# Kernel tuning notes

Measured on AMD Instinct MI355X. Metric: run time of the kernel, lower is better.

The kernel has to match this reference:

```python
import jax, jax.numpy as jnp
from jax import lax
import numpy as np

D_MODEL = 1024
BATCH = 16
SEQ = 256
DEPTH = 4
DEC_BATCH = 4
DEC_SEQ = 1024
PAST_LEN = 256

GRID_W = 64
N_MIXERS = 3
N_MLA = (DEPTH + 2) // N_MIXERS
N_CONV = (DEPTH + 1) // N_MIXERS
N_SSD = DEPTH // N_MIXERS

MLA_HEADS = 16
QK_NOPE = 64
QK_ROPE = 32
QK_DIM = QK_NOPE + QK_ROPE
V_HEAD = 64
Q_LORA = 384
KV_LORA = 256
ROPE_AXIS = QK_ROPE // 2
ROPE_BASE = 10000.0
Q_BLOCK = 128

CONV_WIDTH = 31

SSD_INNER = 2 * D_MODEL
SSD_HEADDIM = 64
SSD_HEADS = SSD_INNER // SSD_HEADDIM
SSD_GROUPS = 4
SSD_STATE = 128
SSD_CONV = 5
SSD_CONV_DIM = SSD_INNER + 2 * SSD_GROUPS * SSD_STATE
SSD_IN_DIM = SSD_INNER + SSD_CONV_DIM + 2 * SSD_HEADS
CHUNK = 128

FFN_HIDDEN = ((8 * D_MODEL + 3 * 256 - 1) // (3 * 256)) * 256
EPS = 1e-6


def rmsnorm(x, g):
    x32 = x.astype(jnp.float32)
    y = x32 * lax.rsqrt(jnp.mean(x32 * x32, axis=-1, keepdims=True) + EPS)
    return (y * g.astype(jnp.float32)).astype(x.dtype)


def layernorm(x, g, b):
    x32 = x.astype(jnp.float32)
    xc = x32 - jnp.mean(x32, axis=-1, keepdims=True)
    y = xc * lax.rsqrt(jnp.mean(xc * xc, axis=-1, keepdims=True) + EPS)
    return (y * g.astype(jnp.float32) + b.astype(jnp.float32)).astype(x.dtype)


def adaln(cond, w, b):
    return jnp.split(jax.nn.silu(cond) @ w + b, 6, axis=-1)


def modulate(h, shift, scale):
    return h * (1 + scale) + shift


def swiglu(h, w_in, w_out):
    a, u = jnp.split(h @ w_in, 2, axis=-1)
    return (jax.nn.silu(a) * u) @ w_out


def axial_angles(n_tok):
    rows = n_tok // GRID_W
    row = jnp.repeat(jnp.arange(rows, dtype=jnp.float32), GRID_W)
    col = jnp.tile(jnp.arange(GRID_W, dtype=jnp.float32), rows)
    inv = ROPE_BASE ** (-jnp.arange(0, ROPE_AXIS, 2, dtype=jnp.float32) / ROPE_AXIS)
    return row[:, None] * inv, col[:, None] * inv


def rotate_half(x, ang):
    m = ang.shape[-1]
    cos = jnp.cos(ang)[:, None, :].astype(x.dtype)
    sin = jnp.sin(ang)[:, None, :].astype(x.dtype)
    x1, x2 = x[..., :m], x[..., m:]
    return jnp.concatenate([x1 * cos - x2 * sin, x2 * cos + x1 * sin], axis=-1)


def axial_rope(x, ang_r, ang_c):
    pe = x[..., QK_NOPE:]
    return jnp.concatenate([x[..., :QK_NOPE], rotate_half(pe[..., :ROPE_AXIS], ang_r),
                            rotate_half(pe[..., ROPE_AXIS:], ang_c)], axis=-1)


def attention(q, k, v):
    b, tq, h, dk = q.shape
    scale = dk ** -0.5
    qb = q.reshape(b, tq // Q_BLOCK, Q_BLOCK, h, dk).transpose(1, 0, 2, 3, 4)

    def block(qi):
        s = jnp.einsum('bqhd,bkhd->bhqk', qi, k).astype(jnp.float32) * scale
        p = jax.nn.softmax(s, axis=-1).astype(v.dtype)
        return jnp.einsum('bhqk,bkhd->bqhd', p, v)

    o = lax.map(block, qb)
    return o.transpose(1, 0, 2, 3, 4).reshape(b, tq, h, v.shape[-1])


def mla_queries(h, w_dq, g_q, w_uq, g_qn):
    b, t, _ = h.shape
    q = (rmsnorm(h @ w_dq, g_q) @ w_uq).reshape(b, t, MLA_HEADS, QK_DIM)
    return rmsnorm(q, g_qn)


def mla_kv_latent(h, w_dkv, g_kv):
    kv = h @ w_dkv
    return rmsnorm(kv[..., :KV_LORA], g_kv), kv[..., KV_LORA:]


def mla_keys_values(ckv, kpe, w_ukv, g_kn):
    b, s, _ = ckv.shape
    kv = (ckv @ w_ukv).reshape(b, s, MLA_HEADS, QK_NOPE + V_HEAD)
    k_pe = jnp.broadcast_to(kpe[:, :, None, :], (b, s, MLA_HEADS, QK_ROPE))
    k = jnp.concatenate([kv[..., :QK_NOPE], k_pe], axis=-1)
    return rmsnorm(k, g_kn), kv[..., QK_NOPE:]


def mla_output(q, k, v, w_o):
    b, t = q.shape[:2]
    return attention(q, k, v).reshape(b, t, MLA_HEADS * V_HEAD) @ w_o


def mla_context(h, w_dq, g_q, w_uq, w_dkv, g_kv, w_ukv, g_qn, g_kn, w_o):
    q = mla_queries(h, w_dq, g_q, w_uq, g_qn)
    ckv, kpe = mla_kv_latent(h, w_dkv, g_kv)
    k, v = mla_keys_values(ckv, kpe, w_ukv, g_kn)
    return mla_output(q, k, v, w_o), ckv, kpe


def mla_latent(h, ckv_ctx, kpe_ctx, ang_r, ang_c, w_dq, g_q, w_uq, w_dkv, g_kv, w_ukv, g_qn, g_kn, w_o):
    q = axial_rope(mla_queries(h, w_dq, g_q, w_uq, g_qn), ang_r, ang_c)
    ckv, kpe = mla_kv_latent(h, w_dkv, g_kv)
    k_l, v_l = mla_keys_values(ckv, kpe, w_ukv, g_kn)
    k_l = axial_rope(k_l, ang_r, ang_c)
    k_c, v_c = mla_keys_values(ckv_ctx, kpe_ctx, w_ukv, g_kn)
    k = jnp.concatenate([k_c, k_l], axis=1)
    v = jnp.concatenate([v_c, v_l], axis=1)
    return mla_output(q, k, v, w_o)


def depthwise_conv(x, w, b):
    pad = (w.shape[0] - 1) // 2
    y = lax.conv_general_dilated(x, w[:, None, :], window_strides=(1,), padding=[(pad, pad)],
                                 dimension_numbers=('NWC', 'WIO', 'NWC'),
                                 feature_group_count=x.shape[-1])
    return y + b


def conv_module(h, w_pw1, b_pw1, w_dw, b_dw, g_ln, b_ln, w_pw2, b_pw2):
    a, g = jnp.split(h @ w_pw1 + b_pw1, 2, axis=-1)
    u = a * jax.nn.sigmoid(g)
    u = jax.nn.silu(layernorm(depthwise_conv(u, w_dw, b_dw), g_ln, b_ln))
    return u @ w_pw2 + b_pw2


def ssd_scan(x, dt, a, bm, cm, d_skip, h0):
    f32 = jnp.float32
    b, L, H, P = x.shape
    G, N = bm.shape[-2:]
    R = H // G
    nc = L // CHUNK
    xr = x.astype(f32).reshape(b, nc, CHUNK, G, R, P)
    dtr = dt.reshape(b, nc, CHUNK, G, R)
    br = bm.astype(f32).reshape(b, nc, CHUNK, G, N)
    cr = cm.astype(f32).reshape(b, nc, CHUNK, G, N)
    a_cum = jnp.cumsum(dtr * a.reshape(G, R), axis=2)
    xdt = xr * dtr[..., None]
    ac = jnp.moveaxis(a_cum, 2, -1)
    seg = ac[..., :, None] - ac[..., None, :]
    lower = jnp.tril(jnp.ones((CHUNK, CHUNK), dtype=bool))
    lmat = jnp.exp(jnp.where(lower, seg, -jnp.inf))
    cb = jnp.einsum('bcign,bcjgn->bcgij', cr, br)
    y_diag = jnp.einsum('bcgrij,bcjgrp->bcigrp', cb[:, :, :, None] * lmat, xdt)
    decay_in = jnp.exp(a_cum[:, :, -1:] - a_cum)
    states = jnp.einsum('bcjgn,bcjgrp->bcgrpn', br, xdt * decay_in[..., None])
    chunk_decay = jnp.exp(a_cum[:, :, -1])

    def step(hc, inp):
        st, dec = inp
        return hc * dec[..., None, None] + st, hc

    h_fin, h_prev = lax.scan(step, h0.astype(f32).reshape(b, G, R, P, N),
                             (jnp.moveaxis(states, 1, 0), jnp.moveaxis(chunk_decay, 1, 0)))
    h_prev = jnp.moveaxis(h_prev, 0, 1)
    y_off = jnp.einsum('bcign,bcgrpn->bcigrp', cr, h_prev) * jnp.exp(a_cum)[..., None]
    y = y_diag + y_off + xr * d_skip.astype(f32).reshape(G, R)[..., None]
    return y.reshape(b, L, H, P).astype(x.dtype), h_fin.reshape(b, H, P, N).astype(x.dtype)


def ssd_mixer(h, h0, w_in, w_conv, b_conv, dt_bias, a_log, d_skip, g_norm, w_out):
    b, t, _ = h.shape
    zxbcdt = h @ w_in
    z = zxbcdt[..., :SSD_INNER]
    xbc = jax.nn.silu(depthwise_conv(zxbcdt[..., SSD_INNER:SSD_INNER + SSD_CONV_DIM], w_conv, b_conv))
    dt_raw = zxbcdt[..., SSD_INNER + SSD_CONV_DIM:].reshape(b, t, 2, SSD_HEADS).astype(jnp.float32)
    gn = SSD_GROUPS * SSD_STATE
    x = xbc[..., :SSD_INNER].reshape(b, t, SSD_HEADS, SSD_HEADDIM)
    bm = xbc[..., SSD_INNER:SSD_INNER + gn].reshape(b, t, SSD_GROUPS, SSD_STATE)
    cm = xbc[..., SSD_INNER + gn:].reshape(b, t, SSD_GROUPS, SSD_STATE)
    dt = jax.nn.softplus(dt_raw + dt_bias.astype(jnp.float32))
    a = -jnp.exp(a_log.astype(jnp.float32))
    flip = lambda u: jnp.flip(u, axis=1)
    y_f, s_f = ssd_scan(x, dt[:, :, 0], a[0], bm, cm, d_skip[0], h0[:, 0])
    y_b, s_b = ssd_scan(flip(x), flip(dt[:, :, 1]), a[1], flip(bm), flip(cm), d_skip[1], h0[:, 1])
    y = (y_f + flip(y_b)).reshape(b, t, SSD_INNER)
    yz = (y * jax.nn.silu(z)).reshape(b, t, SSD_GROUPS, SSD_INNER // SSD_GROUPS)
    y = rmsnorm(yz, g_norm.reshape(SSD_GROUPS, SSD_INNER // SSD_GROUPS)).reshape(b, t, SSD_INNER)
    return y @ w_out, jnp.stack([s_f, s_b], axis=1)


def setup_inputs(seed: int = 0) -> dict:
    key = jax.random.key(seed)
    ks = iter(jax.random.split(key, 48))
    f32 = jnp.float32
    D = D_MODEL

    def nrm(shape, scale=1.0):
        return jax.random.normal(next(ks), shape, f32) * scale

    def gain(shape):
        return 1.0 + nrm(shape, 0.05)

    dt0 = jnp.exp(jax.random.uniform(next(ks), (N_SSD, 2, SSD_HEADS), f32,
                                     minval=np.log(0.001), maxval=np.log(0.1)))
    return {
        'x_prompt': nrm((BATCH, SEQ, D)),
        'x_sample': nrm((DEC_BATCH, DEC_SEQ, D)),
        'cache_ckv': nrm((DEC_BATCH, N_MLA, PAST_LEN, KV_LORA)),
        'cache_kpe': nrm((DEC_BATCH, N_MLA, PAST_LEN, QK_ROPE)),
        'state_ssm': nrm((DEC_BATCH, N_SSD, 2, SSD_HEADS, SSD_HEADDIM, SSD_STATE), 0.1),
        'c': nrm((DEC_BATCH, D)),
        'c_ctx': nrm((D,)),
        'w_ada': nrm((DEPTH, D, 6 * D), 0.5 * D ** -0.5),
        'b_ada': nrm((DEPTH, 6 * D), 0.02),
        'g_norm1': gain((DEPTH, D)),
        'g_norm2': gain((DEPTH, D)),
        'mla_w_dq': nrm((N_MLA, D, Q_LORA), D ** -0.5),
        'mla_g_q': gain((N_MLA, Q_LORA)),
        'mla_w_uq': nrm((N_MLA, Q_LORA, MLA_HEADS * QK_DIM), Q_LORA ** -0.5),
        'mla_w_dkv': nrm((N_MLA, D, KV_LORA + QK_ROPE), D ** -0.5),
        'mla_g_kv': gain((N_MLA, KV_LORA)),
        'mla_w_ukv': nrm((N_MLA, KV_LORA, MLA_HEADS * (QK_NOPE + V_HEAD)), KV_LORA ** -0.5),
        'mla_g_qn': gain((N_MLA, QK_DIM)),
        'mla_g_kn': gain((N_MLA, QK_DIM)),
        'mla_w_o': nrm((N_MLA, MLA_HEADS * V_HEAD, D), (MLA_HEADS * V_HEAD) ** -0.5),
        'cv_w_pw1': nrm((N_CONV, D, 2 * D), D ** -0.5),
        'cv_b_pw1': nrm((N_CONV, 2 * D), 0.02),
        'cv_w_dw': nrm((N_CONV, CONV_WIDTH, D), CONV_WIDTH ** -0.5),
        'cv_b_dw': nrm((N_CONV, D), 0.02),
        'cv_g_ln': gain((N_CONV, D)),
# ... rest of the reference not shown
```

## Files before the change

### kernel.hip

```cpp
#include <hip/hip_runtime.h>
#include <cstdint>
#include <cstdio>

constexpr int DM = 1024, T = 8192, TP = 4096;
constexpr int NCTX = 1024;
constexpr int QL = 384, KVL = 256, ROPE = 32, NOPE = 64, QKD = 96, VH = 64, NH = 16;
constexpr int FFH = 2816;
constexpr int SSI = 2048, SSH = 32, SSP = 64, SSN = 128, SSG = 4, SSCD = 3072, SSIN = 5184;
constexpr float EPS = 1e-6f;
constexpr size_t OUT_YP = 0, OUT_CKV = 8388608, OUT_KPE = 10485760, OUT_SSM = 10747904;

__device__ __forceinline__ int cond_of_row(int r) { return r < TP ? 0 : 1 + ((r - TP) >> 10); }
__device__ __forceinline__ void row_pos(int r, int& t, int& L) { if (r < TP) { t = r & 255; L = 256; } else { t = (r - TP) & 1023; L = 1024; } }
__device__ __forceinline__ float softplus_f(float x) { return fmaxf(x, 0.f) + log1pf(expf(-fabsf(x))); }

__device__ __forceinline__ float rope_inv(int i) { return i == 0 ? 1.f : i == 1 ? 0.31622776601683794f : i == 2 ? 0.1f : i == 3 ? 0.031622776601683794f : i == 4 ? 0.01f : i == 5 ? 0.0031622776601683794f : i == 6 ? 0.001f : 0.00031622776601683794f; }

__device__ __forceinline__ int olane() { int l; asm volatile("v_mbcnt_lo_u32_b32 %0, -1, 0\n\tv_mbcnt_hi_u32_b32 %0, -1, %0" : "=v"(l)); return l; }
__device__ __forceinline__ int obid() { int b = blockIdx.x; asm volatile("" : "+s"(b)); return b; }
namespace pg8 {
#define PG8_LAS __attribute__((address_space(3)))
typedef unsigned short bf16_t;
typedef short bf16x8 __attribute__((ext_vector_type(8)));
typedef float f32x4 __attribute__((ext_vector_type(4)));
// ... 350 lines not shown
    if constexpr (!ALIGN_EPI) { if (wr == 0) PG8_BAR; }
    PG8_BAR;
    if constexpr (Epi::AFTER_DRAIN) { E.fused(acc, cur, wr, wc, fr, fq, lds, wid, lane); S.done(cur); }
#undef PG8_SA
#undef PG8_SB
#undef PG8_STAGE
#undef PG8_LDA
#undef PG8_LDB
#undef PG8_MMA
#undef PG8_WAIT_V
#undef PG8_WAIT_L
#undef PG8_BAR
#undef PG8_SCHED
}
}
constexpr int NWAVES = 8, NTHR = 512;
constexpr size_t MiB = 1u << 20;
constexpr size_t WS_CTL = 0, CTL_ZERO_BYTES = 1 * MiB;
constexpr size_t WS_MODS = 256 * 1024;
constexpr size_t WS_STAT = 768 * 1024;
constexpr size_t WS_SW = 372 * MiB, WS_GT = 374 * MiB;
constexpr size_t WS_ROPE = 1 * MiB;
constexpr size_t WS_W = 2 * MiB;
constexpr size_t W_MLA = WS_W, MLA_WB = 5898240;
constexpr size_t MW_CAT = 0, MW_UQ = 1572864, MW_UKV = 2752512, MW_O = 3801088;
constexpr size_t W_CV1 = WS_W + 2 * MLA_WB, W_CV2 = W_CV1 + 4 * MiB;
constexpr size_t W_SSI = W_CV2 + 2 * MiB, W_SSO = W_SSI + 11010048;
constexpr size_t W_FF = W_SSO + 4 * MiB, FF_WB = 17301504, FW_IN = 0, FW_OUT = 11534336;
static_assert(W_FF + 4 * FF_WB <= 102 * MiB, "weights region");
constexpr size_t WS_H = 102 * MiB;
constexpr size_t WS_CKV = 118 * MiB, CKV_B = (size_t)(T + NCTX) * KVL * 2;
constexpr size_t WS_AR = 128 * MiB;
constexpr size_t A_LAT = WS_AR, A_QN = A_LAT + 24 * MiB, A_QRAW = A_QN + 6 * MiB, A_KVRAW = A_QRAW + 24 * MiB, A_QB = A_KVRAW + 36 * MiB, A_KB = A_QB + 24 * MiB, A_AO = A_KB + 27 * MiB;
constexpr size_t A_U = WS_AR, A_V = A_U + 16 * MiB;
constexpr size_t A_Z = WS_AR, A_XPRE = A_Z + 32 * MiB, A_DTRAW = A_XPRE + 48 * MiB, A_XBC = A_DTRAW + 2 * MiB, A_DT = A_XBC + 48 * MiB, A_Y = A_DT + 2 * MiB, A_YN = A_XPRE, A_ACUM = A_Y + 64 * MiB;
constexpr size_t A_ACT = WS_AR + 200 * MiB;
static_assert(A_AO + 16 * MiB <= A_ACT && A_ACUM + 2 * MiB <= A_ACT && A_ACT + 44 * MiB <= 384 * MiB, "arena map");
constexpr int CW_BAR = 4096;
constexpr int LDS_BYTES = 163840, RING_BYTES = 131072, MISC_OFF = 163840 - 256, PTAB_OFF_C = MISC_OFF - 512;

#define GAS __attribute__((address_space(1)))
#define LAS __attribute__((address_space(3)))
typedef unsigned short bf16;
typedef unsigned v4u __attribute__((ext_vector_type(4)));
typedef unsigned v2u __attribute__((ext_vector_type(2)));
typedef float v4f __attribute__((ext_vector_type(4)));
typedef float v2f __attribute__((ext_vector_type(2)));
typedef GAS unsigned gu32;
#define LDS_WAIT() asm volatile("s_waitcnt lgkmcnt(0)" ::: "memory")
#define LDS_BARRIER() do { asm volatile("s_waitcnt lgkmcnt(0)" ::: "memory"); __builtin_amdgcn_s_barrier(); asm volatile("" ::: "memory"); } while (0)
#define VM_WAIT() asm volatile("s_waitcnt vmcnt(0)" ::: "memory")
__device__ __forceinline__ unsigned f2bf(float f) { unsigned u = __builtin_bit_cast(unsigned, f); return (u + 0x7fffu + ((u >> 16) & 1u)) >> 16; }
__device__ __forceinline__ unsigned pk2(float lo, float hi) { unsigned r; asm("v_cvt_pk_bf16_f32 %0, %1, %2" : "=v"(r) : "v"(lo), "v"(hi)); return r; }
__device__ __forceinline__ float bflo(unsigned u) { return __builtin_bit_cast(float, u << 16); }
__device__ __forceinline__ float bfhi(unsigned u) { return __builtin_bit_cast(float, u & 0xffff0000u); }
__device__ __forceinline__ float bf2f(bf16 b) { return __builtin_bit_cast(float, (unsigned)b << 16); }

#define XB_TMO      128
#define XB_XCNT(j)  (256  + 64 * (j))
#define XB_XSUB(j)  (1280 + 64 * (j))
#define XB_XGEN(j)  (2304 + 64 * (j))
#define XB_TOP      3328
#define XB_TOPGEN   3392
#define XCD_BAR_WORDS 3456
#define XB_SPIN_CAP (1u << 18)

__device__ __forceinline__ unsigned xb_ld(unsigned* p)              { return __hip_atomic_load(p, __ATOMIC_RELAXED, __HIP_MEMORY_SCOPE_AGENT); }
__device__ __forceinline__ unsigned xb_add(unsigned* p, unsigned v) { return __hip_atomic_fetch_add(p, v, __ATOMIC_RELAXED, __HIP_MEMORY_SCOPE_AGENT); }
__device__ __forceinline__ unsigned xb_xcc_id() { return (unsigned)__builtin_amdgcn_s_getreg((3 << 11) | 20) & 0xFu; }
#define XB_SPIN(cond, bar) do { unsigned _sp = 0; while (cond) { __builtin_amdgcn_s_sleep(1); \
    if ((++_sp & 255u) == 0u) { if (xb_ld(&(bar)[XB_TMO])) break; if (_sp > XB_SPIN_CAP) { atomicAdd(&(bar)[XB_TMO], 1u); break; } } } } while (0)

struct XcdBarrier {
    unsigned* bar; unsigned x;
    volatile LAS unsigned* st;
};

__device__ __forceinline__ XcdBarrier xcd_barrier_post(unsigned* bar, volatile LAS unsigned* st) {
    XcdBarrier b; b.bar = bar; b.x = xb_xcc_id(); b.st = st;
    if (threadIdx.x == 0) (void)xb_add(&bar[XB_XCNT(b.x)], 1u);
    return b;
}
__device__ __forceinline__ void xcd_barrier_complete(unsigned* bar, unsigned x, unsigned& nloc, unsigned& nx) {
    const unsigned G = gridDim.x * gridDim.y * gridDim.z;
    unsigned sum, cnt, mine, sp = 0u;
    for (;;) {
        sum = 0u; cnt = 0u; mine = 0u;
#pragma unroll
        for (unsigned j = 0; j < 16; ++j) { const unsigned c = xb_ld(&bar[XB_XCNT(j)]); sum += c; cnt += (c > 0u) ? 1u : 0u; mine = (j == x) ? c : mine; }
        if (sum == G) break;
        __builtin_amdgcn_s_sleep(1);
        if ((++sp & 255u) == 0u) { if (xb_ld(&bar[XB_TMO])) break; if (sp > XB_SPIN_CAP) { atomicAdd(&bar[XB_TMO], 1u); break; } }
    }
    nloc = mine > 0u ? mine : 1u; nx = cnt > 0u ? cnt : 1u;
}

__device__ __forceinline__ void xcd_barrier(const XcdBarrier& b) {
    asm volatile("s_waitcnt vmcnt(0)" ::: "memory");
    __syncthreads();
    if (threadIdx.x == 0) {
        unsigned* bar = b.bar;
        __builtin_amdgcn_s_waitcnt(0);
        unsigned nloc = b.st[0], nx = b.st[1];
        if (nloc == 0u) { xcd_barrier_complete(bar, b.x, nloc, nx); b.st[0] = nloc; b.st[1] = nx; }
        const unsigned old = xb_add(&bar[XB_XSUB(b.x)], 1u);
        const unsigned gen = old / nloc;
        if (old + 1u == (gen + 1u) * nloc) {
            __builtin_amdgcn_fence(__ATOMIC_RELEASE, "agent");
            asm volatile("s_waitcnt vmcnt(0)" ::: "memory");
            const unsigned og = xb_add(&bar[XB_TOP], 1u);
            const unsigned tg = og / nx;
            if (og + 1u == (tg + 1u) * nx) xb_add(&bar[XB_TOPGEN], 1u);
            else XB_SPIN(xb_ld(&bar[XB_TOPGEN]) == tg, bar);
            __builtin_amdgcn_fence(__ATOMIC_ACQUIRE, "agent");
            xb_add(&bar[XB_XGEN(b.x)], 1u);
            asm volatile("s_waitcnt vmcnt(0)" ::: "memory");
        } else {
            XB_SPIN(xb_ld(&bar[XB_XGEN(b.x)]) == gen, bar);
            __builtin_amdgcn_fence(__ATOMIC_ACQUIRE, "agent");
            asm volatile("s_waitcnt vmcnt(0)" ::: "memory");
        }
    }
    __syncthreads();
}

struct Frame {
    LAS unsigned char* lds; int tid, lane, wave, vcu, G, gw, NGW, bx;
    volatile LAS unsigned* PT;
};
constexpr int PT_OUT = 38, PT_WS = 39;
__device__ __forceinline__ const float* ldp(volatile LAS unsigned* PT, int k) {
    const unsigned lo = __builtin_amdgcn_readfirstlane(PT[2 * k]), hi = __builtin_amdgcn_readfirstlane(PT[2 * k + 1]);
    return (const float*)(((unsigned long long)hi << 32) | lo);
}
#define INP(k) ldp(F.PT, (k))
#define WSP ((unsigned char*)ldp(F.PT, PT_WS))
#define OUTP ((float*)ldp(F.PT, PT_OUT))
enum InIdx { I_XP = 0, I_XS, I_CCKV, I_CKPE, I_SSM, I_C, I_CCTX, I_WADA, I_BADA, I_GN1, I_GN2, I_WDQ, I_GQ, I_WUQ, I_WDKV, I_GKV, I_WUKV, I_GQN, I_GKN, I_WO,
             I_CVW1, I_CVB1, I_CVWD, I_CVBD, I_CVGL, I_CVBL, I_CVW2, I_CVB2, I_SSWI, I_SSWC, I_SSBC, I_SSDTB, I_SSAL, I_SSD, I_SSGN, I_SSWO, I_FFWI, I_FFWO };
__device__ __forceinline__ float shx(float v, int lane, int o) { return __builtin_bit_cast(float, __builtin_amdgcn_ds_bpermute((lane ^ o) << 2, __builtin_bit_cast(int, v))); }
__device__ __forceinline__ float wsum(float v, int lane) {
#pragma unroll
// ... 208 lines not shown
__device__ __forceinline__ void rp_mla_fin2(Frame& F, const bf16* qraw, const bf16* kvraw, const float* lat, const float* ckpe_j, const float* gqn, const float* gkn, const float* tab, bf16* Q, bf16* K) {
    for (int idx = F.bx * NTHR + F.tid; idx < T * 32; idx += F.G * NTHR) {
        const int row = idx >> 5, hd = (idx >> 1) & 15, hf = idx & 1; const bool latent = row >= TP; const int tl = (row - TP) & 1023;
        float v[48]; float ss = 0.f;
#pragma unroll
        for (int i = 0; i < 6; ++i) ld8(qraw + (size_t)row * 1536 + hd * 96 + hf * 48 + 8 * i, v + 8 * i);
#pragma unroll
        for (int d = 0; d < 48; ++d) ss += v[d] * v[d];
        ss += shx(ss, F.lane, 1);
        const float r = rsqrtf(ss * (1.f / 96) + EPS) * QSCALE;
#pragma unroll
        for (int d = 0; d < 48; ++d) v[d] = v[d] * r * gqn[hf * 48 + d];
        if (latent && hf) rope32_tab(v + 16, tl, tab);
#pragma unroll
        for (int i = 0; i < 6; ++i) st8(Q + ((size_t)row * 16 + hd) * 96 + hf * 48 + 8 * i, v + 8 * i);
    }
    asm volatile("" ::: "memory");
    for (int idx = F.bx * NTHR + F.tid; idx < (T + NCTX) * 32; idx += F.G * NTHR) {
        const int row = idx >> 5, hd = (idx >> 1) & 15, hf = idx & 1; const bool latent = row >= TP && row < T; const int tl = (row - TP) & 1023;
        float v[48]; float ss = 0.f;
        if (hf == 0) {
#pragma unroll
            for (int i = 0; i < 6; ++i) ld8(kvraw + (size_t)row * 2048 + hd * 128 + 8 * i, v + 8 * i);
        } else {
#pragma unroll
            for (int i = 0; i < 2; ++i) ld8(kvraw + (size_t)row * 2048 + hd * 128 + 48 + 8 * i, v + 8 * i);
            const float* kp = row < T ? lat + (size_t)row * 768 + 640 : ckpe_j + ((size_t)((row - T) >> 8) * 2 * 256 + ((row - T) & 255)) * 32;
#pragma unroll
            for (int i = 0; i < 8; ++i) { const v4f p4 = *(const GAS v4f*)(kp + 4 * i); v[16 + 4 * i] = p4.x; v[17 + 4 * i] = p4.y; v[18 + 4 * i] = p4.z; v[19 + 4 * i] = p4.w; }
        }
#pragma unroll
        for (int d = 0; d < 48; ++d) ss += v[d] * v[d];
        ss += shx(ss, F.lane, 1);
        const float r = rsqrtf(ss * (1.f / 96) + EPS);
#pragma unroll
        for (int d = 0; d < 48; ++d) v[d] = v[d] * r * gkn[hf * 48 + d];
        if (latent && hf) rope32_tab(v + 16, tl, tab);
#pragma unroll
        for (int i = 0; i < 6; ++i) st8(K + ((size_t)row * 16 + hd) * 96 + hf * 48 + 8 * i, v + 8 * i);
    }
}
__device__ __forceinline__ void rp_dwconv(Frame& F, const bf16* u, const float* wdw, const float* bdw, const float* gln, const float* bln, bf16* vout) {
    LAS float* red = (LAS float*)F.lds;
    const int c = 2 * F.tid;
    for (int it = F.vcu; it < T / 16; it += F.G) {
        const int row0 = 16 * it; int t0, L; row_pos(row0, t0, L);
        v2f w[31];
#pragma unroll
        for (int k = 0; k < 31; ++k) w[k] = *(const GAS v2f*)(wdw + k * 1024 + c);
        const v2f bb = *(const GAS v2f*)(bdw + c);
        unsigned pk[46];
#pragma unroll
        for (int rr = 0; rr < 46; ++rr) { const int tt = t0 - 15 + rr; const bool ok = tt >= 0 && tt < L;
            pk[rr] = *(const GAS unsigned*)(u + (size_t)(ok ? row0 - 15 + rr : row0) * 1024 + c); pk[rr] = ok ? pk[rr] : 0u; }
        v2f yy[16];
#pragma unroll
        for (int r = 0; r < 16; ++r) yy[r] = bb;
#pragma unroll
        for (int rr = 0; rr < 46; ++rr) {
            const v2f x = (v2f){bflo(pk[rr]), bfhi(pk[rr])};
#pragma unroll
            for (int r = 0; r < 16; ++r) { const int k = rr - r; if (k >= 0 && k < 31) yy[r] += x * w[k]; }
        }
        float y0[16], y1[16];
#pragma unroll
        for (int r = 0; r < 16; ++r) { y0[r] = yy[r].x; y1[r] = yy[r].y; }
        float s[16];
#pragma unroll
        for (int r = 0; r < 16; ++r) s[r] = y0[r] + y1[r];
#pragma unroll
        for (int o = 1; o < 64; o <<= 1) {
#pragma unroll
            for (int r = 0; r < 16; ++r) s[r] += shx(s[r], F.lane, o); }
        __syncthreads();
        if (F.lane < 16) { float v = s[0];
#pragma unroll
            for (int r = 1; r < 16; ++r) v = F.lane == r ? s[r] : v;
            red[F.wave * 16 + F.lane] = v; }
        __syncthreads();
        float mean[16];
#pragma unroll
        for (int r = 0; r < 16; ++r) { float m = 0.f;
#pragma unroll
            for (int wv = 0; wv < 8; ++wv) m += red[wv * 16 + r];
            mean[r] = m * (1.f / 1024); }
#pragma unroll
        for (int r = 0; r < 16; ++r) { y0[r] -= mean[r]; y1[r] -= mean[r]; s[r] = y0[r] * y0[r] + y1[r] * y1[r]; }
#pragma unroll
        for (int o = 1; o < 64; o <<= 1) {
#pragma unroll
            for (int r = 0; r < 16; ++r) s[r] += shx(s[r], F.lane, o); }
        __syncthreads();
        if (F.lane < 16) { float v = s[0];
#pragma unroll
            for (int r = 1; r < 16; ++r) v = F.lane == r ? s[r] : v;
            red[F.wave * 16 + F.lane] = v; }
        __syncthreads();
        const v2f gg = *(const GAS v2f*)(gln + c), bl = *(const GAS v2f*)(bln + c);
#pragma unroll
        for (int r = 0; r < 16; ++r) { float q = 0.f;
#pragma unroll
            for (int wv = 0; wv < 8; ++wv) q += red[wv * 16 + r];
            const float rs = rsqrtf(q * (1.f / 1024) + EPS);
            const float z0 = y0[r] * rs * gg.x + bl.x, z1 = y1[r] * rs * gg.y + bl.y;
            *(GAS unsigned*)(vout + (size_t)(row0 + r) * 1024 + c) = pk2(z0 / (1.f + __expf(-z0)), z1 / (1.f + __expf(-z1))); }
    }
    __syncthreads();
}
__device__ __forceinline__ void rp_ssd_conv(Frame& F, const bf16* xpre, const float* dtraw, const float* wc, const float* bc, const float* dtb, const float* alog, bf16* xbc, float* dt, float* acum) {
    for (int idx = F.bx * NTHR + F.tid; idx < (T / 32) * 384; idx += F.G * NTHR) {
        const int seg = idx / 384, cg = idx - seg * 384, c0 = 8 * cg, row0 = 32 * seg; int t0, L; row_pos(row0, t0, L);
        float w[5][8], bias[8];
#pragma unroll
        for (int k = 0; k < 5; ++k) { const v4f a = *(const GAS v4f*)(wc + k * 3072 + c0), b2 = *(const GAS v4f*)(wc + k * 3072 + c0 + 4);
            w[k][0] = a.x; w[k][1] = a.y; w[k][2] = a.z; w[k][3] = a.w; w[k][4] = b2.x; w[k][5] = b2.y; w[k][6] = b2.z; w[k][7] = b2.w; }
        { const v4f a = *(const GAS v4f*)(bc + c0), b2 = *(const GAS v4f*)(bc + c0 + 4); bias[0] = a.x; bias[1] = a.y; bias[2] = a.z; bias[3] = a.w; bias[4] = b2.x; bias[5] = b2.y; bias[6] = b2.z; bias[7] = b2.w; }
        float win[5][8];
#pragma unroll
        for (int k = 0; k < 4; ++k) { const int tt = t0 + k - 2;
            if (tt >= 0 && tt < L) ld8(xpre + (size_t)(row0 + k - 2) * 3072 + c0, win[k + 1]);
            else {
#pragma unroll
                for (int i = 0; i < 8; ++i) win[k + 1][i] = 0.f; } }
#pragma unroll 4
        for (int r = 0; r < 32; ++r) {
#pragma unroll
            for (int k = 0; k < 4; ++k)
#pragma unroll
                for (int i = 0; i < 8; ++i) win[k][i] = win[k + 1][i];
            const int tt = t0 + r + 2;
            if (tt < L) ld8(xpre + (size_t)(row0 + r + 2) * 3072 + c0, win[4]);
            else {
#pragma unroll
                for (int i = 0; i < 8; ++i) win[4][i] = 0.f; }
            float a[8];
#pragma unroll
            for (int i = 0; i < 8; ++i) { float v = bias[i];
#pragma unroll
                for (int k = 0; k < 5; ++k) v += win[k][i] * w[k][i];
                a[i] = v / (1.f + __expf(-v)); }
            st8(xbc + (size_t)(row0 + r) * 3072 + c0, a);
        }
    }
    for (int it = F.gw; it < 64 * 64; it += F.NGW) {
        const int ch = it >> 6, e = it & 63, dir = e >> 5, row0 = 128 * ch, lane = F.lane;
        const float aa = -expf(alog[e]), bb = dtb[e];
        const int i0 = dir == 0 ? lane : 127 - lane, i1 = dir == 0 ? lane + 64 : 63 - lane;
        const float d0 = softplus_f(dtraw[(size_t)(row0 + i0) * 64 + e] + bb), d1 = softplus_f(dtraw[(size_t)(row0 + i1) * 64 + e] + bb);
        float s0 = d0 * aa, s1 = d1 * aa;
#pragma unroll
        for (int o = 1; o < 64; o <<= 1) { const float u0 = __builtin_bit_cast(float, __builtin_amdgcn_ds_bpermute((lane - o) << 2, __builtin_bit_cast(int, s0))), u1 = __builtin_bit_cast(float, __builtin_amdgcn_ds_bpermute((lane - o) << 2, __builtin_bit_cast(int, s1)));
            if (lane >= o) { s0 += u0; s1 += u1; } }
        s1 += __builtin_bit_cast(float, __builtin_amdgcn_readlane(__builtin_bit_cast(int, s0), 63));
        dt[(size_t)(row0 + i0) * 64 + e] = d0; dt[(size_t)(row0 + i1) * 64 + e] = d1;
        acum[(size_t)(row0 + i0) * 64 + e] = s0; acum[(size_t)(row0 + i1) * 64 + e] = s1;
    }
}
__device__ __forceinline__ void rp_ssd_gate(Frame& F, const bf16* y, const bf16* z, const float* gn, bf16* yn) {
    for (int row = F.gw; row < T; row += F.NGW) {
#pragma unroll
        for (int g = 0; g < 4; ++g) { const int c0 = g * 512 + 8 * F.lane; float zz[8], v[8]; ld8(z + (size_t)row * 2048 + c0, zz);
            float yb[8]; ld8(y + (size_t)row * 2048 + c0, v); ld8(y + (size_t)(T + row) * 2048 + c0, yb);
#pragma unroll
            for (int i = 0; i < 8; ++i) v[i] += yb[i];
            float ss = 0.f;
#pragma unroll
            for (int i = 0; i < 8; ++i) { v[i] = v[i] * zz[i] / (1.f + __expf(-zz[i])); ss += v[i] * v[i]; }
            const float r = rsqrtf(wsum(ss, F.lane) * (1.f / 512) + EPS);
#pragma unroll
            for (int i = 0; i < 8; ++i) v[i] = v[i] * r * gn[c0 + i];
            st8(yn + (size_t)row * 2048 + c0, v); }
    }
}

typedef short a_bf16x8 __attribute__((ext_vector_type(8)));
typedef short a_s16x4 __attribute__((ext_vector_type(4)));
typedef float a_f32x16 __attribute__((ext_vector_type(16)));
typedef float a_f32x2 __attribute__((ext_vector_type(2))); typedef __bf16 a_bf16x2 __attribute__((ext_vector_type(2)));
__device__ __forceinline__ unsigned a_cvtpk(float lo, float hi) { a_f32x2 v = {lo, hi}; a_bf16x2 b = __builtin_convertvector(v, a_bf16x2); return __builtin_bit_cast(unsigned, b); }
__device__ __forceinline__ a_s16x4 a_vtr(const LAS unsigned char* p) { return __builtin_bit_cast(a_s16x4, __builtin_amdgcn_ds_read_tr16_b64_v4i16((LAS a_s16x4*)p)); }
constexpr int AT_KS = 208, AT_VS = 192, AT_KB = 64 * AT_KS, AT_VB = 64 * AT_VS, AT_VOFF = 2 * AT_KB;
__device__ __forceinline__ void at_tile(Frame& F, LAS unsigned char* lds, int buf, int lane, const a_bf16x8 (&qf)[6], a_f32x16& o0, a_f32x16& o1, float& m, float& l) {
    const int r32 = lane & 31, hi = lane >> 5;
    a_f32x16 p0, p1;
#pragma unroll
    for (int r = 0; r < 16; ++r) { p0[r] = 0.f; p1[r] = 0.f; }
    { const LAS unsigned char* kp = lds + buf * AT_KB + r32 * AT_KS + hi * 16;
#pragma unroll
      for (int s = 0; s < 6; ++s) { const a_bf16x8 a0 = *(const LAS a_bf16x8*)(kp + 32 * s), a1 = *(const LAS a_bf16x8*)(kp + 32 * AT_KS + 32 * s);
          p0 = __builtin_amdgcn_mfma_f32_32x32x16_bf16(a0, qf[s], p0, 0, 0, 0); p1 = __builtin_amdgcn_mfma_f32_32x32x16_bf16(a1, qf[s], p1, 0, 0, 0); } }

    float mx = fmaxf(p0[0], p1[0]);
#pragma unroll
    for (int r = 1; r < 16; ++r) mx = fmaxf(mx, fmaxf(p0[r], p1[r]));
    mx = fmaxf(mx, shx(mx, lane, 32));
    const float mn = fmaxf(m, mx), alpha = __builtin_amdgcn_exp2f(m - mn); m = mn;
    float ps = 0.f;
#pragma unroll
    for (int r = 0; r < 16; ++r) { p0[r] = __builtin_amdgcn_exp2f(p0[r] - mn); p1[r] = __builtin_amdgcn_exp2f(p1[r] - mn); ps += p0[r] + p1[r]; }
    l = l * alpha + ps;
#pragma unroll
    for (int r = 0; r < 16; ++r) { o0[r] *= alpha; o1[r] *= alpha; }
    v4u pw[4];
    pw[0] = (v4u){a_cvtpk(p0[0], p0[1]), a_cvtpk(p0[2], p0[3]), a_cvtpk(p0[4], p0[5]), a_cvtpk(p0[6], p0[7])};
    pw[1] = (v4u){a_cvtpk(p0[8], p0[9]), a_cvtpk(p0[10], p0[11]), a_cvtpk(p0[12], p0[13]), a_cvtpk(p0[14], p0[15])};
    pw[2] = (v4u){a_cvtpk(p1[0], p1[1]), a_cvtpk(p1[2], p1[3]), a_cvtpk(p1[4], p1[5]), a_cvtpk(p1[6], p1[7])};
    pw[3] = (v4u){a_cvtpk(p1[8], p1[9]), a_cvtpk(p1[10], p1[11]), a_cvtpk(p1[12], p1[13]), a_cvtpk(p1[14], p1[15])};

    const LAS unsigned char* vp0 = lds + AT_VOFF + buf * AT_VB + (4 * hi + ((lane & 15) >> 2)) * AT_VS + (16 * ((lane >> 4) & 1) + 4 * (lane & 3)) * 2;
    a_s16x4 vl0[4], vh0[4], vl1[4], vh1[4];
#pragma unroll
    for (int bs = 0; bs < 4; ++bs) { const LAS unsigned char* vq = vp0 + (16 * bs) * AT_VS; vl0[bs] = a_vtr(vq); vh0[bs] = a_vtr(vq + 8 * AT_VS); vl1[bs] = a_vtr(vq + 64); vh1[bs] = a_vtr(vq + 8 * AT_VS + 64); }
#pragma unroll
    for (int bs = 0; bs < 4; ++bs) {
        const a_bf16x8 v0 = (a_bf16x8){vl0[bs][0], vl0[bs][1], vl0[bs][2], vl0[bs][3], vh0[bs][0], vh0[bs][1], vh0[bs][2], vh0[bs][3]}, v1 = (a_bf16x8){vl1[bs][0], vl1[bs][1], vl1[bs][2], vl1[bs][3], vh1[bs][0], vh1[bs][1], vh1[bs][2], vh1[bs][3]};
        const a_bf16x8 pb = __builtin_bit_cast(a_bf16x8, pw[bs]);
        o0 = __builtin_amdgcn_mfma_f32_32x32x16_bf16(v0, pb, o0, 0, 0, 0); o1 = __builtin_amdgcn_mfma_f32_32x32x16_bf16(v1, pb, o1, 0, 0, 0); }
}
__device__ __forceinline__ void ph_attn(Frame& F, const bf16* Q, const bf16* K, const bf16* KV, bf16* AO) {
    const int lane = F.lane, r32 = lane & 31, hi = lane >> 5, wave = F.wave, tid = F.tid;
    LAS unsigned char* lds = F.lds;
    const int kr_a = tid / 12, kp_a = tid % 12, kr_b = (tid + 512) / 12, kp_b = (tid + 512) % 12, vr = tid >> 3, vp = tid & 7;
    const bool has_b = tid < 256;
    for (int uu = F.vcu; uu < 512; uu += F.G) {
        int head, q0, NT, kbase_ctx, kbase_lat;
        if (uu < 256) { const int seq = uu >> 4; head = uu & 15; q0 = seq * 256; NT = 4; kbase_ctx = seq * 256; kbase_lat = 0; }
        else { const int u2 = uu - 256, b = u2 >> 6, qb = u2 & 3; head = (u2 >> 2) & 15; q0 = TP + b * 1024 + qb * 256; NT = 20; kbase_ctx = T + b * 256; kbase_lat = TP + b * 1024; }
        a_bf16x8 qf[6];
        { const bf16* qp = Q + ((size_t)(q0 + wave * 32 + r32) * 16 + head) * 96 + hi * 8;
#pragma unroll
          for (int s = 0; s < 6; ++s) qf[s] = *(const GAS a_bf16x8*)(qp + 16 * s); }
        a_f32x16 o0, o1;
#pragma unroll
        for (int r = 0; r < 16; ++r) { o0[r] = 0.f; o1[r] = 0.f; }
        float m = -INFINITY, l = 0.f;
        v4u ka0, kb0, vv0, ka1, kb1, vv1, ka2, kb2_, vv2;
#define AT_LOAD(t, KA, KB2, VV) do { const int kr0_ = (t) < 4 ? kbase_ctx + 64 * (t) : kbase_lat + 64 * ((t) - 4); \
            KA = *(const GAS v4u*)(K + ((size_t)(kr0_ + kr_a) * 16 + head) * 96 + kp_a * 8); \
            if (has_b) KB2 = *(const GAS v4u*)(K + ((size_t)(kr0_ + kr_b) * 16 + head) * 96 + kp_b * 8); \
            VV = *(const GAS v4u*)(KV + (size_t)(kr0_ + vr) * 2048 + head * 128 + 64 + vp * 8); } while (0)
#define AT_STORE(buf, KA, KB2, VV) do { *(LAS v4u*)(lds + (buf) * AT_KB + kr_a * AT_KS + kp_a * 16) = KA; \
            if (has_b) *(LAS v4u*)(lds + (buf) * AT_KB + kr_b * AT_KS + kp_b * 16) = KB2; \
            *(LAS v4u*)(lds + AT_VOFF + (buf) * AT_VB + vr * AT_VS + vp * 16) = VV; } while (0)
#define AT_STEP(k, SA, SB, SC, SD_, SE_, SF_, SG, SH, SI) if (t + (k) < NT) { \
            if (t + (k) + 3 < NT) AT_LOAD(t + (k) + 3, SA, SB, SC);            \
            at_tile(F, lds, (k) & 1, lane, qf, o0, o1, m, l); \
            if (t + (k) + 1 < NT) AT_STORE(((k) + 1) & 1, SD_, SE_, SF_);       \
            LDS_BARRIER(); }
        AT_LOAD(0, ka0, kb0, vv0); AT_LOAD(1, ka1, kb1, vv1); AT_LOAD(2, ka2, kb2_, vv2);
        AT_STORE(0, ka0, kb0, vv0);
        LDS_BARRIER();
#pragma unroll 1
        for (int t = 0; t < NT; t += 6) {
            AT_STEP(0, ka0, kb0, vv0, ka1, kb1, vv1, 0, 0, 0)
            AT_STEP(1, ka1, kb1, vv1, ka2, kb2_, vv2, 0, 0, 0)
            AT_STEP(2, ka2, kb2_, vv2, ka0, kb0, vv0, 0, 0, 0)
            AT_STEP(3, ka0, kb0, vv0, ka1, kb1, vv1, 0, 0, 0)
            AT_STEP(4, ka1, kb1, vv1, ka2, kb2_, vv2, 0, 0, 0)
            AT_STEP(5, ka2, kb2_, vv2, ka0, kb0, vv0, 0, 0, 0)
        }
#undef AT_STEP
#undef AT_LOAD
#undef AT_STORE
        l += shx(l, lane, 32);
        const float il = 1.f / l;
        bf16* op = AO + (size_t)(q0 + wave * 32 + r32) * 1024 + head * 64 + 4 * hi;
#pragma unroll
        for (int g4 = 0; g4 < 4; ++g4) {
            v2u w0; w0.x = a_cvtpk(o0[4 * g4] * il, o0[4 * g4 + 1] * il); w0.y = a_cvtpk(o0[4 * g4 + 2] * il, o0[4 * g4 + 3] * il); *(GAS v2u*)(op + 8 * g4) = w0;
            v2u w1; w1.x = a_cvtpk(o1[4 * g4] * il, o1[4 * g4 + 1] * il); w1.y = a_cvtpk(o1[4 * g4 + 2] * il, o1[4 * g4 + 3] * il); *(GAS v2u*)(op + 32 + 8 * g4) = w1; }

    }
}
constexpr int SC_ST = 272, SC_XS = 144;
constexpr int SC_C = 0, SC_B = 128 * SC_ST, SC_M = 2 * 128 * SC_ST, SC_H = 3 * 128 * SC_ST, SC_X = SC_H + 64 * SC_ST, SC_XW = SC_X + 128 * SC_XS, SC_ARR = SC_XW + 128 * SC_XS;
static_assert(SC_ARR + 4 * 128 * 4 + 16 <= PTAB_OFF_C, "scan LDS map");
__device__ __forceinline__ int a_crow(int r, int hi) { return (r & 3) + 8 * (r >> 2) + 4 * hi; }
__device__ __forceinline__ void ph_scan(Frame& F, const bf16* xbc, const float* dt, const float* acg, const float* dsk, const float* st0, bf16* y, float* out) {
    const int lane = F.lane, r32 = lane & 31, hi = lane >> 5, wave = F.wave, tid = F.tid;
    LAS unsigned char* lds = F.lds;
    LAS float* acum = (LAS float*)(lds + SC_ARR); LAS float* wj = acum + 128; LAS float* ei = acum + 256; LAS float* dtj = acum + 384; LAS float* misc = acum + 512;
    const int q4 = (lane & 15) >> 2, gg = (lane >> 4) & 1, p4 = lane & 3;
    const int ib = wave >> 1, pb = wave & 1, nb = wave >> 1;
    v4u cr[4], br[4], xr[2];
    float pdt[2], pac[2], plast, pac_t, pdt_t;
#define SC_GLOADP(rowb_, g_, hd_, dir_) do { const int row0_ = (rowb_); \
        _Pragma("unroll") for (int k = 0; k < 4; ++k) { const int q = tid + 512 * k, rr = q >> 4, pp = q & 15; \
            cr[k] = *(const GAS v4u*)(xbc + (size_t)(row0_ + rr) * 3072 + 2560 + (g_) * 128 + pp * 8); br[k] = *(const GAS v4u*)(xbc + (size_t)(row0_ + rr) * 3072 + 2048 + (g_) * 128 + pp * 8); } \
        _Pragma("unroll") for (int k = 0; k < 2; ++k) { const int q = tid + 512 * k, rr = q >> 3, pp = q & 7; xr[k] = *(const GAS v4u*)(xbc + (size_t)(row0_ + rr) * 3072 + (hd_) * 64 + pp * 8); \
            pdt[k] = dt[(size_t)(row0_ + rr) * 64 + (dir_) * 32 + (hd_)]; pac[k] = acg[(size_t)(row0_ + rr) * 64 + (dir_) * 32 + (hd_)]; } \
        plast = acg[(size_t)(row0_ + ((dir_) == 0 ? 127 : 0)) * 64 + (dir_) * 32 + (hd_)]; \
        pac_t = acg[(size_t)(row0_ + (tid & 127)) * 64 + (dir_) * 32 + (hd_)]; pdt_t = dt[(size_t)(row0_ + (tid & 127)) * 64 + (dir_) * 32 + (hd_)]; } while (0)
#define SC_ITEM(slot_, ii_, seq_, hd_) do { if ((slot_) < 128) { seq_ = 16 + ((slot_) >> 5); hd_ = (slot_) & 31; } else { const int pi_ = 4 * ((slot_) - 128) + (ii_); seq_ = pi_ >> 5; hd_ = pi_ & 31; } } while (0)
    for (int slot = F.vcu; slot < 256; slot += F.G) {
        const int nitem = slot < 128 ? 1 : 4;
        { int seq0, hd0; SC_ITEM(slot, 0, seq0, hd0); SC_GLOADP(seq0 < 16 ? seq0 * 256 : TP + (seq0 - 16) * 1024, hd0 >> 3, hd0, 0); }
#pragma unroll 1
        for (int ii = 0; ii < nitem; ++ii) {
            int seq, hd;
            if (slot < 128) { seq = 16 + (slot >> 5); hd = slot & 31; } else { const int pi = 4 * (slot - 128) + ii; seq = pi >> 5; hd = pi & 31; }
            const int g = hd >> 3, r0 = seq < 16 ? seq * 256 : TP + (seq - 16) * 1024, nc = seq < 16 ? 2 : 8;
#pragma unroll 1
            for (int dir = 0; dir < 2; ++dir) {
                const float dd = dsk[dir * 32 + hd];
                a_f32x16 hacc;
                if (seq < 16) {
#pragma unroll
                    for (int r = 0; r < 16; ++r) hacc[r] = 0.f;
                } else { const float* s0 = st0 + ((((size_t)(seq - 16) * 2 + dir) * 32 + hd) * 64 + 32 * pb + r32) * 128 + 32 * nb + 4 * hi;
#pragma unroll
                    for (int g4 = 0; g4 < 4; ++g4) { const v4f t4 = *(const GAS v4f*)(s0 + 8 * g4); hacc[4 * g4] = t4.x; hacc[4 * g4 + 1] = t4.y; hacc[4 * g4 + 2] = t4.z; hacc[4 * g4 + 3] = t4.w; } }
#pragma unroll
                for (int g4 = 0; g4 < 4; ++g4) { v2u w; w.x = a_cvtpk(hacc[4 * g4], hacc[4 * g4 + 1]); w.y = a_cvtpk(hacc[4 * g4 + 2], hacc[4 * g4 + 3]);
                    *(LAS v2u*)(lds + SC_H + (32 * pb + r32) * SC_ST + (32 * nb + 8 * g4 + 4 * hi) * 2) = w; }
#pragma unroll 1
                for (int cc = 0; cc < nc; ++cc) {
                    const int c = dir == 0 ? cc : nc - 1 - cc, row0 = r0 + c * 128;
                    const int e = dir * 32 + hd;
// ... 193 lines not shown
```

Measured before the change: 1.675 ms.

## Batch barrier polling loads, hoist conv loads, and use fast sigmoid/reciprocal

Several unrelated micro-optimisations. The cross-XCD barrier poll now issues eight dword loads back to back with a single wait instead of serial atomic loads. The depthwise conv and the SSD causal conv are restructured so all loads are issued before any masking, with the SSD conv register-blocked into 8-row groups and packed v2f FMAs. SiLU divisions become a fast sigmoid built from exp2 and rcp intrinsics, and the attention normaliser uses rcp. The approximate reciprocals and exponentials slightly change numerics, and the larger SSD conv blocking raises register pressure.

```diff
diff --git a/kernel.hip b/kernel.hip
--- a/kernel.hip
+++ b/kernel.hip
@@ -426,6 +426,7 @@
 #define VM_WAIT() asm volatile("s_waitcnt vmcnt(0)" ::: "memory")
 __device__ __forceinline__ unsigned f2bf(float f) { unsigned u = __builtin_bit_cast(unsigned, f); return (u + 0x7fffu + ((u >> 16) & 1u)) >> 16; }
 __device__ __forceinline__ unsigned pk2(float lo, float hi) { unsigned r; asm("v_cvt_pk_bf16_f32 %0, %1, %2" : "=v"(r) : "v"(lo), "v"(hi)); return r; }
+__device__ __forceinline__ float fast_sig(float x) { return __builtin_amdgcn_rcpf(1.f + __builtin_amdgcn_exp2f(-1.4426950408889634f * x)); }
 __device__ __forceinline__ float bflo(unsigned u) { return __builtin_bit_cast(float, u << 16); }
 __device__ __forceinline__ float bfhi(unsigned u) { return __builtin_bit_cast(float, u & 0xffff0000u); }
 __device__ __forceinline__ float bf2f(bf16 b) { return __builtin_bit_cast(float, (unsigned)b << 16); }
@@ -461,7 +462,14 @@
     for (;;) {
         sum = 0u; cnt = 0u; mine = 0u;
 #pragma unroll
-        for (unsigned j = 0; j < 16; ++j) { const unsigned c = xb_ld(&bar[XB_XCNT(j)]); sum += c; cnt += (c > 0u) ? 1u : 0u; mine = (j == x) ? c : mine; }
+        for (unsigned j = 0; j < 16; j += 8) {
+            unsigned c[8]; const unsigned* p = bar + XB_XCNT(j);
+            asm volatile("global_load_dword %0, %8, off sc1\n\tglobal_load_dword %1, %8, off offset:256 sc1\n\tglobal_load_dword %2, %8, off offset:512 sc1\n\tglobal_load_dword %3, %8, off offset:768 sc1\n\t"
+                         "global_load_dword %4, %8, off offset:1024 sc1\n\tglobal_load_dword %5, %8, off offset:1280 sc1\n\tglobal_load_dword %6, %8, off offset:1536 sc1\n\tglobal_load_dword %7, %8, off offset:1792 sc1\n\t"
+                         "s_waitcnt vmcnt(0)"
+                         : "=&v"(c[0]), "=&v"(c[1]), "=&v"(c[2]), "=&v"(c[3]), "=&v"(c[4]), "=&v"(c[5]), "=&v"(c[6]), "=&v"(c[7]) : "v"(p) : "memory");
+#pragma unroll
+            for (unsigned i = 0; i < 8; ++i) { sum += c[i]; cnt += (c[i] > 0u) ? 1u : 0u; mine = (j + i == x) ? c[i] : mine; } }
         if (sum == G) break;
         __builtin_amdgcn_s_sleep(1);
         if ((++sp & 255u) == 0u) { if (xb_ld(&bar[XB_TMO])) break; if (sp > XB_SPIN_CAP) { atomicAdd(&bar[XB_TMO], 1u); break; } }
@@ -776,7 +784,10 @@
         unsigned pk[46];
 #pragma unroll
         for (int rr = 0; rr < 46; ++rr) { const int tt = t0 - 15 + rr; const bool ok = tt >= 0 && tt < L;
-            pk[rr] = *(const GAS unsigned*)(u + (size_t)(ok ? row0 - 15 + rr : row0) * 1024 + c); pk[rr] = ok ? pk[rr] : 0u; }
+            pk[rr] = *(const GAS unsigned*)(u + (size_t)(ok ? row0 - 15 + rr : row0) * 1024 + c); }
+        __builtin_amdgcn_sched_barrier(0);
+#pragma unroll
+        for (int rr = 0; rr < 46; ++rr) { const int tt = t0 - 15 + rr; pk[rr] = (tt >= 0 && tt < L) ? pk[rr] : 0u; }
         v2f yy[16];
 #pragma unroll
         for (int r = 0; r < 16; ++r) yy[r] = bb;
@@ -827,44 +838,60 @@
             for (int wv = 0; wv < 8; ++wv) q += red[wv * 16 + r];
             const float rs = rsqrtf(q * (1.f / 1024) + EPS);
             const float z0 = y0[r] * rs * gg.x + bl.x, z1 = y1[r] * rs * gg.y + bl.y;
-            *(GAS unsigned*)(vout + (size_t)(row0 + r) * 1024 + c) = pk2(z0 / (1.f + __expf(-z0)), z1 / (1.f + __expf(-z1))); }
+            *(GAS unsigned*)(vout + (size_t)(row0 + r) * 1024 + c) = pk2(z0 * fast_sig(z0), z1 * fast_sig(z1)); }
     }
     __syncthreads();
 }
 __device__ __forceinline__ void rp_ssd_conv(Frame& F, const bf16* xpre, const float* dtraw, const float* wc, const float* bc, const float* dtb, const float* alog, bf16* xbc, float* dt, float* acum) {
     for (int idx = F.bx * NTHR + F.tid; idx < (T / 32) * 384; idx += F.G * NTHR) {
         const int seg = idx / 384, cg = idx - seg * 384, c0 = 8 * cg, row0 = 32 * seg; int t0, L; row_pos(row0, t0, L);
-        float w[5][8], bias[8];
-#pragma unroll
-        for (int k = 0; k < 5; ++k) { const v4f a = *(const GAS v4f*)(wc + k * 3072 + c0), b2 = *(const GAS v4f*)(wc + k * 3072 + c0 + 4);
-            w[k][0] = a.x; w[k][1] = a.y; w[k][2] = a.z; w[k][3] = a.w; w[k][4] = b2.x; w[k][5] = b2.y; w[k][6] = b2.z; w[k][7] = b2.w; }
-        { const v4f a = *(const GAS v4f*)(bc + c0), b2 = *(const GAS v4f*)(bc + c0 + 4); bias[0] = a.x; bias[1] = a.y; bias[2] = a.z; bias[3] = a.w; bias[4] = b2.x; bias[5] = b2.y; bias[6] = b2.z; bias[7] = b2.w; }
-        float win[5][8];
-#pragma unroll
-        for (int k = 0; k < 4; ++k) { const int tt = t0 + k - 2;
-            if (tt >= 0 && tt < L) ld8(xpre + (size_t)(row0 + k - 2) * 3072 + c0, win[k + 1]);
-            else {
-#pragma unroll
-                for (int i = 0; i < 8; ++i) win[k + 1][i] = 0.f; } }
-#pragma unroll 4
-        for (int r = 0; r < 32; ++r) {
-#pragma unroll
-            for (int k = 0; k < 4; ++k)
-#pragma unroll
-                for (int i = 0; i < 8; ++i) win[k][i] = win[k + 1][i];
-            const int tt = t0 + r + 2;
-            if (tt < L) ld8(xpre + (size_t)(row0 + r + 2) * 3072 + c0, win[4]);
-            else {
-#pragma unroll
-                for (int i = 0; i < 8; ++i) win[4][i] = 0.f; }
-            float a[8];
-#pragma unroll
-            for (int i = 0; i < 8; ++i) { float v = bias[i];
-#pragma unroll
-                for (int k = 0; k < 5; ++k) v += win[k][i] * w[k][i];
-                a[i] = v / (1.f + __expf(-v)); }
-            st8(xbc + (size_t)(row0 + r) * 3072 + c0, a);
-        }
+        v2f w2[5][4], b2[4];
+#pragma unroll
+        for (int k = 0; k < 5; ++k) { const v4f a = *(const GAS v4f*)(wc + k * 3072 + c0), b = *(const GAS v4f*)(wc + k * 3072 + c0 + 4);
+            w2[k][0] = (v2f){a.x, a.y}; w2[k][1] = (v2f){a.z, a.w}; w2[k][2] = (v2f){b.x, b.y}; w2[k][3] = (v2f){b.z, b.w}; }
+        { const v4f a = *(const GAS v4f*)(bc + c0), b = *(const GAS v4f*)(bc + c0 + 4); b2[0] = (v2f){a.x, a.y}; b2[1] = (v2f){a.z, a.w}; b2[2] = (v2f){b.x, b.y}; b2[3] = (v2f){b.z, b.w}; }
+        const bf16* base = xpre + (size_t)row0 * 3072 + c0;
+#define SSC_OK(j) ((t0 + (j)) >= 0 && (t0 + (j)) < L)
+#define SSC_LD(j) (*(const GAS v4u*)(base + (ptrdiff_t)(SSC_OK(j) ? (j) : 0) * 3072))
+        v4u carry[4], cur[8], nxt[8];
+#pragma unroll
+        for (int k = 0; k < 4; ++k) carry[k] = SSC_LD(k - 2);
+#pragma unroll
+        for (int k = 0; k < 8; ++k) cur[k] = SSC_LD(k + 2);
+        __builtin_amdgcn_sched_barrier(0);
+#pragma unroll
+        for (int k = 0; k < 4; ++k) if (!SSC_OK(k - 2)) carry[k] = (v4u){0u, 0u, 0u, 0u};
+#pragma unroll
+        for (int k = 0; k < 8; ++k) if (!SSC_OK(k + 2)) cur[k] = (v4u){0u, 0u, 0u, 0u};
+#pragma unroll
+        for (int c = 0; c < 4; ++c) {
+            if (c < 3) {
+#pragma unroll
+                for (int k = 0; k < 8; ++k) nxt[k] = SSC_LD(8 * c + 10 + k); }
+            __builtin_amdgcn_sched_barrier(0);
+            v2f acc[8][4];
+#pragma unroll
+            for (int o = 0; o < 8; ++o)
+#pragma unroll
+                for (int p2 = 0; p2 < 4; ++p2) acc[o][p2] = b2[p2];
+#pragma unroll
+            for (int q = 0; q < 12; ++q) { const v4u rw = q < 4 ? carry[q] : cur[q - 4];
+                const v2f x0 = (v2f){bflo(rw.x), bfhi(rw.x)}, x1 = (v2f){bflo(rw.y), bfhi(rw.y)}, x2 = (v2f){bflo(rw.z), bfhi(rw.z)}, x3 = (v2f){bflo(rw.w), bfhi(rw.w)};
+#pragma unroll
+                for (int o = 0; o < 8; ++o) { const int k = q - o; if (k >= 0 && k < 5) { acc[o][0] += x0 * w2[k][0]; acc[o][1] += x1 * w2[k][1]; acc[o][2] += x2 * w2[k][2]; acc[o][3] += x3 * w2[k][3]; } } }
+#pragma unroll
+            for (int o = 0; o < 8; ++o) { v4u ow;
+                { const v2f v = acc[o][0]; ow.x = pk2(v.x * fast_sig(v.x), v.y * fast_sig(v.y)); } { const v2f v = acc[o][1]; ow.y = pk2(v.x * fast_sig(v.x), v.y * fast_sig(v.y)); }
+                { const v2f v = acc[o][2]; ow.z = pk2(v.x * fast_sig(v.x), v.y * fast_sig(v.y)); } { const v2f v = acc[o][3]; ow.w = pk2(v.x * fast_sig(v.x), v.y * fast_sig(v.y)); }
+                *(GAS v4u*)(xbc + (size_t)(row0 + 8 * c + o) * 3072 + c0) = ow; }
+#pragma unroll
+            for (int k = 0; k < 4; ++k) carry[k] = cur[4 + k];
+            if (c < 3) {
+#pragma unroll
+                for (int k = 0; k < 8; ++k) cur[k] = SSC_OK(8 * c + 10 + k) ? nxt[k] : (v4u){0u, 0u, 0u, 0u}; }
+        }
+#undef SSC_OK
+#undef SSC_LD
     }
     for (int it = F.gw; it < 64 * 64; it += F.NGW) {
         const int ch = it >> 6, e = it & 63, dir = e >> 5, row0 = 128 * ch, lane = F.lane;
@@ -889,7 +916,7 @@
             for (int i = 0; i < 8; ++i) v[i] += yb[i];
             float ss = 0.f;
 #pragma unroll
-            for (int i = 0; i < 8; ++i) { v[i] = v[i] * zz[i] / (1.f + __expf(-zz[i])); ss += v[i] * v[i]; }
+            for (int i = 0; i < 8; ++i) { v[i] = v[i] * zz[i] * fast_sig(zz[i]); ss += v[i] * v[i]; }
             const float r = rsqrtf(wsum(ss, F.lane) * (1.f / 512) + EPS);
 #pragma unroll
             for (int i = 0; i < 8; ++i) v[i] = v[i] * r * gn[c0 + i];
@@ -987,7 +1014,7 @@
 #undef AT_LOAD
 #undef AT_STORE
         l += shx(l, lane, 32);
-        const float il = 1.f / l;
+        const float il = __builtin_amdgcn_rcpf(l);
         bf16* op = AO + (size_t)(q0 + wave * 32 + r32) * 1024 + head * 64 + 4 * hi;
 #pragma unroll
         for (int g4 = 0; g4 < 4; ++g4) {
```

New measurement: 1.614 ms. 1.04x faster.
